# Kernel tuning notes

Measured on AMD Instinct MI355X. Metric: run time of the kernel, lower is better.

## Reference

```python
"""Two layers of a hybrid bidirectional encoder trunk applied to two request groups with shared weights.

Inputs:
  x_prompt (BATCH, SEQ, D_MODEL), x_sample (DEC_BATCH, DEC_SEQ, D_MODEL)
  per-layer weights stacked on a leading DEPTH axis.
Outputs:
  (y_prompt (BATCH, SEQ, D_MODEL), y_sample (DEC_BATCH, DEC_SEQ, D_MODEL))

Each layer: x + RMSNorm_post(W_o( sum_b sigmoid(m_b) * P_b(branch_b * silu(g_b)) )), where all
branch inputs, SiLU gates and merge gates come from ONE projection of RMSNorm_pre(x):
  A: 2-D neighbourhood attention on a (ROWS x GRID_W) token grid, window min(8,ROWS) x 16, clamped
     at borders, learned per-head 2-D relative position bias.
  B: FNet mixing: real part of the 2-D DFT over (positions, group channels) per channel group.
  C: Conformer convolution module: GLU -> centred depthwise conv (width 31) -> LayerNorm -> swish,
     with its final pointwise projection being the branch projection P_C.
"""
import jax, jax.numpy as jnp
from jax import lax
import numpy as np

D_MODEL = 1024
BATCH = 32
SEQ = 2048
DEPTH = 2
DEC_BATCH = 4
DEC_SEQ = 8192

GRID_W = 64
WIN_R = 8
WIN_C = 16
NA_HEADS = 8
NA_HEAD_DIM = 64
NA_WIDTH = NA_HEADS * NA_HEAD_DIM
FT_GROUPS = 4
FT_GROUP_DIM = 64
FT_WIDTH = FT_GROUPS * FT_GROUP_DIM
CV_WIDTH = 256
CV_KERNEL = 31
NORM_EPS = 1e-6
NEG_INF = -1e30
SPLIT_SIZES = (NA_WIDTH, NA_WIDTH, NA_WIDTH, NA_WIDTH,
               FT_WIDTH, FT_WIDTH,
               CV_WIDTH, CV_WIDTH, CV_WIDTH,
               D_MODEL, D_MODEL, D_MODEL)
D_IN = sum(SPLIT_SIZES)


def rms_norm(x, g):
    x32 = x.astype(jnp.float32)
    y = x32 * lax.rsqrt(jnp.mean(x32 * x32, axis=-1, keepdims=True) + NORM_EPS)
    return (y * g.astype(jnp.float32)).astype(x.dtype)


def layer_norm(x, g, b):
    x32 = x.astype(jnp.float32)
    mu = jnp.mean(x32, axis=-1, keepdims=True)
    xc = x32 - mu
    var = jnp.mean(xc * xc, axis=-1, keepdims=True)
    y = xc * lax.rsqrt(var + NORM_EPS) * g.astype(jnp.float32) + b.astype(jnp.float32)
    return y.astype(x.dtype)


def neighbourhood_attention(q, k, v, rel_pos_bias):
    b, l = q.shape[0], q.shape[1]
    rows = l // GRID_W
    wr = min(WIN_R, rows)
    qg = q.reshape(b, rows, GRID_W, NA_HEADS, NA_HEAD_DIM) * (NA_HEAD_DIM ** -0.5)
    kg = k.reshape(b, rows, GRID_W, NA_HEADS, NA_HEAD_DIM)
    vg = v.reshape(b, rows, GRID_W, NA_HEADS, NA_HEAD_DIM)
    col = jnp.arange(GRID_W)
    c_start = jnp.clip(col - WIN_C // 2, 0, GRID_W - WIN_C)
    col_valid = (col[None, :] >= c_start[:, None]) & (col[None, :] < c_start[:, None] + WIN_C)
    dc_idx = jnp.clip(col[None, :] - col[:, None] + WIN_C - 1, 0, 2 * WIN_C - 2)
    bias_c = rel_pos_bias[:, :, dc_idx]

    def row_block(r):
        r_start = jnp.clip(r - wr // 2, 0, rows - wr)
        k_blk = lax.dynamic_slice_in_dim(kg, r_start, wr, axis=1)
        v_blk = lax.dynamic_slice_in_dim(vg, r_start, wr, axis=1)
        q_row = lax.dynamic_index_in_dim(qg, r, axis=1, keepdims=False)
        dr_idx = r_start + jnp.arange(wr) - r + WIN_R - 1
        bias = jnp.take(bias_c, dr_idx, axis=1).transpose(0, 2, 1, 3)
        s = jnp.einsum('bqhd,bikhd->bhqik', q_row, k_blk).astype(jnp.float32)
        s = s + bias[None].astype(jnp.float32)
        s = jnp.where(col_valid[None, None, :, None, :], s, NEG_INF)
        p = jax.nn.softmax(s.reshape(b, NA_HEADS, GRID_W, wr * GRID_W), axis=-1)
        p = p.reshape(b, NA_HEADS, GRID_W, wr, GRID_W).astype(v.dtype)
        return jnp.einsum('bhqik,bikhd->bqhd', p, v_blk)

    out = lax.map(row_block, jnp.arange(rows))
    return out.transpose(1, 0, 2, 3, 4).reshape(b, l, NA_WIDTH)


def fourier_mix(u):
    b, l, _ = u.shape
    ug = u.reshape(b, l, FT_GROUPS, FT_GROUP_DIM).astype(jnp.float32)
    f = jnp.fft.fft2(ug, axes=(1, 3), norm="ortho").real
    return f.reshape(b, l, FT_WIDTH).astype(u.dtype)


def conformer_conv(u_val, u_glu_gate, dw_w, dw_b, ln_g, ln_b):
    h = u_val * jax.nn.sigmoid(u_glu_gate)
    h = lax.conv_general_dilated(
        h, dw_w.astype(h.dtype)[:, None, :], window_strides=(1,),
        padding=[(CV_KERNEL // 2, CV_KERNEL // 2)],
        dimension_numbers=('NWC', 'WIO', 'NWC'), feature_group_count=CV_WIDTH) + dw_b
    return jax.nn.silu(layer_norm(h, ln_g, ln_b))


def encoder_layer(x, pre_g, post_g, w_in, rpb, dw_w, dw_b, cn_g, cn_b, w_a, w_b, w_c, w_o):
    b, l, _ = x.shape
    h = rms_norm(x, pre_g)
    z = h @ w_in
    split_pts = np.cumsum(SPLIT_SIZES)[:-1].tolist()
    (q, k, v, gate_a, u_b, gate_b, c_val, c_glu, gate_c,
     merge_a, merge_b, merge_c) = jnp.split(z, split_pts, axis=-1)
    heads = lambda t: t.reshape(b, l, NA_HEADS, NA_HEAD_DIM)
    y_a = neighbourhood_attention(heads(q), heads(k), heads(v), rpb) * jax.nn.silu(gate_a)
    y_b = fourier_mix(u_b) * jax.nn.silu(gate_b)
    y_c = conformer_conv(c_val, c_glu, dw_w, dw_b, cn_g, cn_b) * jax.nn.silu(gate_c)
    merged = (jax.nn.sigmoid(merge_a) * (y_a @ w_a)
              + jax.nn.sigmoid(merge_b) * (y_b @ w_b)
              + jax.nn.sigmoid(merge_c) * (y_c @ w_c))
    return x + rms_norm(merged @ w_o, post_g)


def setup_inputs(seed: int = 0) -> dict:
    key = jax.random.key(seed)
    ks = jax.random.split(key, 16)
    f32 = jnp.float32
    nrm = lambda k, shape, scale: (jax.random.normal(k, shape, f32) * scale).astype(f32)
    return {
        "x_prompt": nrm(ks[0], (BATCH, SEQ, D_MODEL), 1.0),
        "x_sample": nrm(ks[1], (DEC_BATCH, DEC_SEQ, D_MODEL), 1.0),
        "pre_norm_g": 1.0 + nrm(ks[2], (DEPTH, D_MODEL), 0.05),
        "post_norm_g": 1.0 + nrm(ks[3], (DEPTH, D_MODEL), 0.05),
        "w_in": nrm(ks[4], (DEPTH, D_MODEL, D_IN), D_MODEL ** -0.5),
        "rel_pos_bias": nrm(ks[5], (DEPTH, NA_HEADS, 2 * WIN_R - 1, 2 * WIN_C - 1), 0.5),
        "c_dw_w": nrm(ks[6], (DEPTH, CV_KERNEL, CV_WIDTH), CV_KERNEL ** -0.5),
        "c_dw_b": nrm(ks[7], (DEPTH, CV_WIDTH), 0.02),
        "c_norm_g": 1.0 + nrm(ks[8], (DEPTH, CV_WIDTH), 0.05),
        "c_norm_b": nrm(ks[9], (DEPTH, CV_WIDTH), 0.02),
        "w_a_out": nrm(ks[10], (DEPTH, NA_WIDTH, D_MODEL), NA_WIDTH ** -0.5),
        "w_b_out": nrm(ks[11], (DEPTH, FT_WIDTH, D_MODEL), FT_WIDTH ** -0.5),
        "w_c_out": nrm(ks[12], (DEPTH, CV_WIDTH, D_MODEL), CV_WIDTH ** -0.5),
        "w_o": nrm(ks[13], (DEPTH, D_MODEL, D_MODEL), D_MODEL ** -0.5),
    }


def reference(x_prompt, x_sample, pre_norm_g, post_norm_g, w_in, rel_pos_bias, c_dw_w, c_dw_b,
              c_norm_g, c_norm_b, w_a_out, w_b_out, w_c_out, w_o):
    y_prompt = x_prompt
    y_sample = x_sample
    for i in range(DEPTH):
        params = (pre_norm_g[i], post_norm_g[i], w_in[i], rel_pos_bias[i], c_dw_w[i], c_dw_b[i],
                  c_norm_g[i], c_norm_b[i], w_a_out[i], w_b_out[i], w_c_out[i], w_o[i])
        y_prompt = encoder_layer(y_prompt, *params)
        y_sample = encoder_layer(y_sample, *params)
    return (y_prompt, y_sample)
```

## Files before the change

kernel.hip:

```cpp
#include <hip/hip_runtime.h>
#include <hip/hip_cooperative_groups.h>
#include <cstdio>
#include <cstdint>
namespace cg = cooperative_groups;

#ifndef MK_ONE_LAUNCH
#define MK_ONE_LAUNCH 1
#endif

#ifndef PH_MASK
#define PH_MASK 0xFFFF
#endif
#define PHON(k) (((PH_MASK) >> (k)) & 1)
#define LAS __attribute__((address_space(3)))
typedef unsigned short bf16_t;
typedef short bf16x8 __attribute__((ext_vector_type(8)));
typedef short s16x4 __attribute__((ext_vector_type(4)));
typedef float f32x4 __attribute__((ext_vector_type(4)));
typedef unsigned u32x4 __attribute__((ext_vector_type(4)));
typedef unsigned u32x2 __attribute__((ext_vector_type(2)));

constexpr int DM = 1024;
constexpr int MP = 65536;
constexpr int MTOK = 98304;
// ... 256 lines not shown
#define EPI_COLS8_BEGIN  _Pragma("unroll") for (int bj = 0; bj < 2; ++bj) { const int col = bj * HALF + wc * 32 + 8 * fq; const f32x4 v0 = acc[ai][bj][m][0], v1 = acc[ai][bj][m][1];

struct EpiG1 {
    const float* rs; bf16_t* ZM; bf16_t* ZT;
    __device__ __forceinline__ void operator()(const f32x4 (&acc)[2][2][4][2], const Unit& u, int wr, int wc, int fr, int fq) const {
        const int pn = u.pn;
        if (pn >= 4 && pn < 6) {
            const int d0 = (pn - 4) * 256;
            EPI_ROWS_BEGIN
            EPI_COLS_BEGIN
                GAS bf16_t* d = (GAS bf16_t*)ZT + ((size_t)(row >> 6) * 512 + d0 + col) * 64 + (row & 63);
                const unsigned w0 = pk2(v[0], v[1]), w1 = pk2(v[2], v[3]);
                d[0] = (bf16_t)w0; d[64] = (bf16_t)(w0 >> 16); d[128] = (bf16_t)w1; d[192] = (bf16_t)(w1 >> 16);
            EPI_END
        } else if (pn >= 6 && pn < 8) {
            const int j0 = (pn - 6) * 256;
            EPI_ROWS_BEGIN
            EPI_COLS_BEGIN
                GAS bf16_t* d = (GAS bf16_t*)ZT + (size_t)MTOK * 512 + ((size_t)(row >> 9) * 512 + j0 + col) * 512 + (row & 511);
                const unsigned w0 = pk2(v[0], v[1]), w1 = pk2(v[2], v[3]);
                d[0] = (bf16_t)w0; d[512] = (bf16_t)(w0 >> 16); d[1024] = (bf16_t)w1; d[1536] = (bf16_t)(w1 >> 16);
            EPI_END
        } else {
            const int cm = (pn < 4 ? pn : pn - 4) * 256;
            EPI_ROWS_BEGIN
            EPI_COLS8_BEGIN
                u32x4 w; w.x = pk2(v0[0], v0[1]); w.y = pk2(v0[2], v0[3]); w.z = pk2(v1[0], v1[1]); w.w = pk2(v1[2], v1[3]);
                *(GAS u32x4*)((GAS bf16_t*)ZM + (size_t)row * ZMW + cm + col) = w;
            EPI_END
        }
    }
};
struct EpiDFT {
    bf16_t* Y;
    __device__ __forceinline__ void operator()(const f32x4 (&acc)[2][2][4][2], const Unit& u, int wr, int wc, int fr, int fq) const {
        int tok0, R, q;
        if (u.pm < 128) { tok0 = (u.pm >> 2) * 2048; R = 4; q = u.pm & 3; } else { const int t = u.pm - 128; tok0 = MP + (t >> 4) * 8192; R = 16; q = t & 15; }
        EPI_ROWS_BEGIN const int p = row - u.pm * BM;
        EPI_COLS_BEGIN
            const int k0 = u.pn * BM + col;
            GAS bf16_t* d = (GAS bf16_t*)Y + (size_t)(tok0 + R * k0 + q) * DM + 512 + p;
            const unsigned w0 = pk2(v[0], v[1]), w1 = pk2(v[2], v[3]);
            d[0] = (bf16_t)w0; d[(size_t)R * DM] = (bf16_t)(w0 >> 16); d[(size_t)2 * R * DM] = (bf16_t)w1; d[(size_t)3 * R * DM] = (bf16_t)(w1 >> 16);
        EPI_END
    }
};
struct EpiG2 {
    const float* rs; bf16_t* Y;
    __device__ __forceinline__ void operator()(const f32x4 (&acc)[2][2][4][2], const Unit& u, int wr, int wc, int fr, int fq) const {
        EPI_ROWS_BEGIN
        EPI_COLS8_BEGIN
            GAS u32x4* p = (GAS u32x4*)((GAS bf16_t*)Y + (size_t)row * DM + u.pn * BM + col);
            const u32x4 y = *p; u32x4 w;
            w.x = pk2(bflo(y.x) * siluf_(v0[0]), bfhi(y.x) * siluf_(v0[1])); w.y = pk2(bflo(y.y) * siluf_(v0[2]), bfhi(y.y) * siluf_(v0[3]));
            w.z = pk2(bflo(y.z) * siluf_(v1[0]), bfhi(y.z) * siluf_(v1[1])); w.w = pk2(bflo(y.w) * siluf_(v1[2]), bfhi(y.w) * siluf_(v1[3]));
            *p = w;
        EPI_END
    }
};
struct ProgG34 {
    StaticOrder S; const bf16_t* Y; const bf16_t* XB; const char* wsb; const bf16_t* WM; int layer;
    __device__ __forceinline__ bool next(int i, UnitX& u) const { Unit t; if (!S.next(i / 6, t)) return false; u.pm = t.pm; u.pn = t.pn; u.seg = i % 6; return true; }
    __device__ __forceinline__ void desc(const UnitX& u, const char*& A, const char*& B, int& lda, int& ldb, int& nt) const {
        const int b = u.seg >> 1; lda = DM;
        if (u.seg & 1) { A = (const char*)(XB + (size_t)u.pm * BM * DM); B = (const char*)(WM + (size_t)b * DM * DM + (size_t)u.pn * BM * DM); ldb = DM; nt = DM / BK; }
        else { const int kb = (b == 0) ? 512 : 256, ac = (b == 0) ? 0 : (b == 1 ? 512 : 768);
            const size_t woff = (size_t)((b == 0) ? 26 : 27 + b) * MiB + (size_t)layer * ((b == 0) ? MiB : MiB / 2);
            const bf16_t* w = (const bf16_t*)(wsb + woff);
            A = (const char*)(Y + (size_t)u.pm * BM * DM + ac); B = (const char*)(w + (size_t)u.pn * BM * kb); ldb = kb; nt = kb / BK; }
    }
};
struct EpiG34 {
    const float* rs; bf16_t* PT; bf16_t* MT; bf16_t* MG;
    __device__ __forceinline__ void operator()(const f32x4 (&acc)[2][2][4][2], const UnitX& u, int wr, int wc, int fr_, int fq_) const {
        int fr = fr_, fq = fq_; asm volatile("" : "+v"(fr), "+v"(fq));
        if ((u.seg & 1) == 0) {
            EPI_ROWS_BEGIN
            EPI_COLS8_BEGIN
                u32x4 w; w.x = pk2(v0[0], v0[1]); w.y = pk2(v0[2], v0[3]); w.z = pk2(v1[0], v1[1]); w.w = pk2(v1[2], v1[3]);
                *(GAS u32x4*)(PT + (size_t)(row - u.pm * BM) * 256 + col) = w;
            EPI_END
        } else {
            const int mode = u.seg >> 1;
            EPI_ROWS_BEGIN
            EPI_COLS8_BEGIN
                const size_t toff = (size_t)(row - u.pm * BM) * 256 + col;
                const u32x4 pv = *(const GAS u32x4*)(PT + toff);
                float r0 = bflo(pv.x) * sigmoidf_(v0[0]), r1 = bfhi(pv.x) * sigmoidf_(v0[1]), r2 = bflo(pv.y) * sigmoidf_(v0[2]), r3 = bfhi(pv.y) * sigmoidf_(v0[3]);
                float r4 = bflo(pv.z) * sigmoidf_(v1[0]), r5 = bfhi(pv.z) * sigmoidf_(v1[1]), r6 = bflo(pv.w) * sigmoidf_(v1[2]), r7 = bfhi(pv.w) * sigmoidf_(v1[3]);
                if (mode) { const u32x4 mv = *(const GAS u32x4*)(MT + toff); r0 += bflo(mv.x); r1 += bfhi(mv.x); r2 += bflo(mv.y); r3 += bfhi(mv.y); r4 += bflo(mv.z); r5 += bfhi(mv.z); r6 += bflo(mv.w); r7 += bfhi(mv.w); }
                u32x4 w; w.x = pk2(r0, r1); w.y = pk2(r2, r3); w.z = pk2(r4, r5); w.w = pk2(r6, r7);
                if (mode == 2) *(GAS u32x4*)(MG + (size_t)row * DM + u.pn * BM + col) = w; else *(GAS u32x4*)(MT + toff) = w;
            EPI_END
        }
    }
};
struct EpiG5 {
    bf16_t* O; float* ss;
    __device__ __forceinline__ void operator()(const f32x4 (&acc)[2][2][4][2], const Unit& u, int wr, int wc, int fr, int fq) const {
        EPI_ROWS_BEGIN float q = 0.f;
        EPI_COLS8_BEGIN
            u32x4 w; w.x = pk2(v0[0], v0[1]); w.y = pk2(v0[2], v0[3]); w.z = pk2(v1[0], v1[1]); w.w = pk2(v1[2], v1[3]);
            *(GAS u32x4*)((GAS bf16_t*)O + (size_t)row * DM + u.pn * BM + col) = w;
            q += ((v0[0] * v0[0] + v0[1] * v0[1]) + (v0[2] * v0[2] + v0[3] * v0[3])) + ((v1[0] * v1[0] + v1[1] * v1[1]) + (v1[2] * v1[2] + v1[3] * v1[3]));
        }
            q += __shfl_xor(q, 16); q += __shfl_xor(q, 32);
            if (fq == 0) atomicAdd(ss + row, q);
        }
    }
};
}

__device__ __forceinline__ void transpose_item(const float* W, int K, int pitch, int c0, int ncols, bf16_t* WT, int row_off, const float* g, float scale, LAS float* scr, int item, int lane) {
    const int nblk = ncols / 32, kb = item / nblk, nb = item % nblk, k0 = 64 * kb, n0 = 32 * nb;
#pragma unroll 8
    for (int i = 0; i < 32; ++i) { const int kk = 2 * i + (lane >> 5); float w = W[(size_t)(k0 + kk) * pitch + c0 + n0 + (lane & 31)] * scale; if (g) w *= g[k0 + kk]; scr[kk * 33 + (lane & 31)] = w; }
    LDS_WAIT(); asm volatile("" ::: "memory");
    const int c = lane & 7;
#pragma unroll
    for (int j = 0; j < 4; ++j) { const int n = (lane >> 3) + 8 * j; const LAS float* s = scr + (8 * c) * 33 + n;
        u32x4 o; o.x = pk2(s[0 * 33], s[1 * 33]); o.y = pk2(s[2 * 33], s[3 * 33]); o.z = pk2(s[4 * 33], s[5 * 33]); o.w = pk2(s[6 * 33], s[7 * 33]);
        *(u32x4*)(WT + (size_t)(row_off + n0 + n) * K + k0 + 8 * c) = o; }
    LDS_WAIT(); asm volatile("" ::: "memory");
}

struct Args { const float* in[14]; float* out; unsigned char* ws; int ph_lo, ph_hi; };

__device__ __forceinline__ void grid_row_info(int gr, int& seqbase, int& r, int& nrows) {
    if (gr < 1024) { seqbase = (gr >> 5) << 11; r = gr & 31; nrows = 32; } else { const int g2 = gr - 1024; seqbase = MP + ((g2 >> 7) << 13); r = g2 & 127; nrows = 128; }
}

constexpr int AT_KSLOT = 9216, AT_VSLOT = 8704, AT_VOFF = 73728, AT_BOFF = 143360;
__device__ __forceinline__ void attn_fill_issue(const GAS bf16_t* ZM, const GAS bf16_t* ZT, int tok0, int head, int tid, u32x4& kreg, u32x4& vreg) {
    kreg = *(const GAS u32x4*)(ZM + (size_t)(tok0 + (tid >> 3)) * ZMW + 512 + head * 64 + (tid & 7) * 8);
    vreg = *(const GAS u32x4*)(ZT + ((size_t)(tok0 >> 6) * 512 + head * 64) * 64 + tid * 8);
}
__device__ __forceinline__ void attn_fill_write(LAS unsigned char* lds, int slot, int tid, const u32x4 kreg, const u32x4 vreg) {
    *(LAS u32x4*)(lds + slot * AT_KSLOT + (tid >> 3) * 144 + (tid & 7) * 16) = kreg;
    LAS u32x2* vp = (LAS u32x2*)(lds + AT_VOFF + slot * AT_VSLOT + (tid >> 3) * 136 + (tid & 7) * 16);
    u32x2 a; a.x = vreg.x; a.y = vreg.y; u32x2 b; b.x = vreg.z; b.y = vreg.w;
    vp[0] = a; vp[1] = b;
}
__device__ __forceinline__ void attn_row_lds(LAS unsigned char* lds, int seqbase, int r, int rs, int head, int lane, int wave, const bf16x8 bq0, const bf16x8 bq1, GAS bf16_t* Y, const float (&bc)[64]) {
    const int g = wave & 3, dh = wave >> 2;
    const int qi = lane & 15, h4 = lane >> 4;
    const int cs = (g == 0) ? 0 : (g == 1) ? 8 : (g == 2) ? 24 : 32;
    const int qc = 16 * g + qi;
    const int qtok = seqbase + r * 64 + qc;
    int cst = qc - 8; cst = cst < 0 ? 0 : cst; cst = cst > 48 ? 48 : cst;
    f32x4 S[16];
    float mx = -3.0e38f;
#pragma unroll
    for (int t = 0; t < 16; ++t) {
        const int kr = t >> 1, hf = t & 1;
        const int slot = (rs + kr) & 7;
        const LAS unsigned char* kp = lds + slot * AT_KSLOT + (cs + 16 * hf + qi) * 144 + h4 * 16;
        const bf16x8 ak0 = *(const LAS bf16x8*)kp, ak1 = *(const LAS bf16x8*)(kp + 64);
        f32x4 s = {0.f, 0.f, 0.f, 0.f};
        s = __builtin_amdgcn_mfma_f32_16x16x32_bf16(ak0, bq0, s, 0, 0, 0);
        s = __builtin_amdgcn_mfma_f32_16x16x32_bf16(ak1, bq1, s, 0, 0, 0);
#pragma unroll
        for (int e = 0; e < 4; ++e) { const float val = s[e] + bc[t * 4 + e]; s[e] = val; mx = fmaxf(mx, val); }
        S[t] = s;
    }
    mx = fmaxf(mx, __shfl_xor(mx, 16)); mx = fmaxf(mx, __shfl_xor(mx, 32));
    float sum = 0.f;
    bf16x8 pf[8];
#pragma unroll
    for (int kr = 0; kr < 8; ++kr) {
        const f32x4 a = S[kr * 2], b = S[kr * 2 + 1];
        const float p0 = __expf(a[0] - mx), p1 = __expf(a[1] - mx), p2 = __expf(a[2] - mx), p3 = __expf(a[3] - mx);
        const float p4 = __expf(b[0] - mx), p5 = __expf(b[1] - mx), p6 = __expf(b[2] - mx), p7 = __expf(b[3] - mx);
        sum += ((p0 + p1) + (p2 + p3)) + ((p4 + p5) + (p6 + p7));
        u32x4 w; w.x = pk2(p0, p1); w.y = pk2(p2, p3); w.z = pk2(p4, p5); w.w = pk2(p6, p7);
        pf[kr] = __builtin_bit_cast(bf16x8, w);
    }
    sum += __shfl_xor(sum, 16); sum += __shfl_xor(sum, 32);
    const float inv = 1.0f / sum;
    GAS bf16_t* yp = Y + (size_t)qtok * DM + head * 64 + 4 * h4;
#pragma unroll
    for (int dti = 0; dti < 2; ++dti) {
        const int dt = 2 * dh + dti;
        f32x4 o = {0.f, 0.f, 0.f, 0.f};
#pragma unroll
        for (int kr = 0; kr < 8; ++kr) {
            const int slot = (rs + kr) & 7;
            const LAS unsigned char* vp = lds + AT_VOFF + slot * AT_VSLOT + (dt * 16 + qi) * 136 + (cs + 4 * h4) * 2;
            const u32x2 lo = *(const LAS u32x2*)vp, hi = *(const LAS u32x2*)(vp + 32);
            u32x4 w; w.x = lo.x; w.y = lo.y; w.z = hi.x; w.w = hi.y;
            o = __builtin_amdgcn_mfma_f32_16x16x32_bf16(__builtin_bit_cast(bf16x8, w), pf[kr], o, 0, 0, 0);
        }
        u32x2 w; w.x = pk2(o[0] * inv, o[1] * inv); w.y = pk2(o[2] * inv, o[3] * inv);
        *(GAS u32x2*)(yp + dt * 16) = w;
    }
}
__device__ __forceinline__ void attn_unit(LAS unsigned char* lds, int seqbase, int nrows, int ra, int rb, int head, int tid, int lane, int wave,
                                          const bf16_t* ZM_, const bf16_t* ZT_, bf16_t* Y_, const float* rpb) {
    const GAS bf16_t* ZM = (const GAS bf16_t*)ZM_; const GAS bf16_t* ZT = (const GAS bf16_t*)ZT_; GAS bf16_t* Y = (GAS bf16_t*)Y_;
    int rs = ra - 4; rs = rs < 0 ? 0 : rs; rs = rs > nrows - 8 ? nrows - 8 : rs;
    {   u32x4 kreg[8], vreg[8];
#pragma unroll
        for (int k = 0; k < 8; ++k) attn_fill_issue(ZM, ZT, seqbase + (rs + k) * 64, head, tid, kreg[k], vreg[k]);
        LAS float* bw = (LAS float*)(lds + AT_BOFF);
        if (tid < 465) bw[tid] = rpb[head * 465 + tid];
#pragma unroll
        for (int k = 0; k < 8; ++k) attn_fill_write(lds, (rs + k) & 7, tid, kreg[k], vreg[k]);
    }
    const GAS bf16_t* qbase = ZM + (size_t)(seqbase + 16 * (wave & 3) + (lane & 15)) * ZMW + head * 64 + 8 * (lane >> 4);
    bf16x8 q0 = *(const GAS bf16x8*)(qbase + (size_t)ra * 64 * ZMW), q1 = *(const GAS bf16x8*)(qbase + (size_t)ra * 64 * ZMW + 32);
    __syncthreads();
    float bc[64]; int cdelta = 1000;
#pragma unroll
    for (int i = 0; i < 64; ++i) bc[i] = 0.f;
#pragma unroll 1
    for (int r = ra; r < rb; ++r) {
        if (rs - r != cdelta) {
            cdelta = rs - r;
            const LAS float* bias = (const LAS float*)(lds + AT_BOFF);
            const int g_ = wave & 3, qi_ = lane & 15, h4_ = lane >> 4, cs_ = (g_ == 0) ? 0 : (g_ == 1) ? 8 : (g_ == 2) ? 24 : 32, qc_ = 16 * g_ + qi_;
            int cst_ = qc_ - 8; cst_ = cst_ < 0 ? 0 : cst_; cst_ = cst_ > 48 ? 48 : cst_;
#pragma unroll
            for (int t = 0; t < 16; ++t)
#pragma unroll
                for (int e = 0; e < 4; ++e) {
                    const int kc = cs_ + 16 * (t & 1) + 4 * h4_ + e; int dc = kc - qc_ + 15; dc = dc < 0 ? 0 : dc; dc = dc > 30 ? 30 : dc;
                    const float b = bias[(cdelta + (t >> 1) + 7) * 31 + dc];
                    bc[t * 4 + e] = ((kc >= cst_) && (kc < cst_ + 16)) ? b : -1.0e30f;
                }
        }
        const int rq = (r + 1 < rb) ? r + 1 : r;
        const bf16x8 nq0 = *(const GAS bf16x8*)(qbase + (size_t)rq * 64 * ZMW), nq1 = *(const GAS bf16x8*)(qbase + (size_t)rq * 64 * ZMW + 32);
        int rsn = r + 1 - 4; rsn = rsn < 0 ? 0 : rsn; rsn = rsn > nrows - 8 ? nrows - 8 : rsn;
        const bool adv = (r + 1 < rb) && (rsn != rs);
        u32x4 kreg = {0u, 0u, 0u, 0u}, vreg = {0u, 0u, 0u, 0u};
        if (adv) attn_fill_issue(ZM, ZT, seqbase + (rsn + 7) * 64, head, tid, kreg, vreg);
        attn_row_lds(lds, seqbase, r, rs, head, lane, wave, q0, q1, Y, bc);
        __syncthreads();
        if (adv) attn_fill_write(lds, (rsn + 7) & 7, tid, kreg, vreg);
        __syncthreads();
        rs = rsn; q0 = nq0; q1 = nq1;
    }
}

template <int R>
__device__ __forceinline__ void butterfly_unit(int tok0, int rowbase  , int p, int lp, const bf16_t* ZT, bf16_t* YQ) {
    constexpr int L = 512 * R;
    const bf16_t* zre = ZT + (size_t)MTOK * 512 + ((size_t)(tok0 >> 9) * 512 + p) * 512 + lp;
    const bf16_t* zim = zre + 256 * 512;
    float xr[R], xi[R];
#pragma unroll
    for (int s = 0; s < R; ++s) { xr[s] = bf2f(zre[(size_t)s * 512 * 512]); xi[s] = bf2f(zim[(size_t)s * 512 * 512]); }
    const float scale = rsqrtf(64.0f * (float)L);
#pragma unroll 1
    for (int q = 0; q < R; ++q) {
        float wr_, wi_; sincospif(-2.0f * (float)q / (float)R, &wi_, &wr_);
        float yr = xr[R - 1], yi = xi[R - 1];
#pragma unroll
        for (int s = R - 2; s >= 0; --s) { const float tr = yr * wr_ - yi * wi_ + xr[s], ti = yr * wi_ + yi * wr_ + xi[s]; yr = tr; yi = ti; }
        float tr_, ti_; sincospif(-2.0f * (float)(q * lp) / (float)L, &ti_, &tr_);
        const float orr = (yr * tr_ - yi * ti_) * scale, oi = (yr * ti_ + yi * tr_) * scale;
        bf16_t* d = YQ + (size_t)(rowbase + q * 256) * 1024 + lp;
        d[0] = (bf16_t)f2bf(orr); d[512] = (bf16_t)f2bf(oi);
    }
}

__global__ void __launch_bounds__(NWAVES * 64, 2) fwd_kernel(Args args) {
    extern __shared__ __attribute__((aligned(16))) unsigned char lds_raw[];
    LAS unsigned char* lds = (LAS unsigned char*)lds_raw;
    const int G = gridDim.x, bx = blockIdx.x;
    for (int ph = args.ph_lo; ph < args.ph_hi; ++ph) {
        if (ph > args.ph_lo) { cg::this_grid().sync(); }
        int tid = threadIdx.x; asm volatile("" : "+v"(tid));
        const int lane = tid & 63, wave = __builtin_amdgcn_readfirstlane(tid >> 6);
        const int gw = bx * NWAVES + wave, NGW = G * NWAVES;
        unsigned char* ws = args.ws; asm volatile("" : "+s"(ws));
        const float* x_prompt = args.in[0]; const float* x_sample = args.in[1];
        float* out = args.out;
        bf16_t* XB = (bf16_t*)(ws + WS_XB); bf16_t* OB = XB;
        bf16_t* ZM = (bf16_t*)(ws + WS_ZM); bf16_t* PB = ZM;
        bf16_t* ZT = (bf16_t*)(ws + WS_ZT); bf16_t* MG = ZT;
        bf16_t* YQ = (bf16_t*)(ws + WS_YQ);
        bf16_t* Y = (bf16_t*)(ws + WS_Y);
        bf16_t* TT = (bf16_t*)(ws + WS_T);
        float* RS = (float*)(ws + WS_RS); float* SS = (float*)(ws + WS_SS);
        const int layer = (ph == 0) ? 0 : (ph - 1) / 7;
        const int sub = (ph == 0) ? -1 : (ph - 1) % 7;
        const bf16_t* WIN = (const bf16_t*)(ws + WS_WIN) + (size_t)layer * NG1 * DM;
        const bf16_t* WG = (const bf16_t*)(ws + WS_WG) + (size_t)layer * DM * DM;
        const bf16_t* WM = (const bf16_t*)(ws + WS_WM) + (size_t)layer * 3072 * DM;
        const bf16_t* WA = (const bf16_t*)(ws + WS_WA) + (size_t)layer * DM * 512;
        const bf16_t* WB = (const bf16_t*)(ws + WS_WB) + (size_t)layer * DM * 256;
        const bf16_t* WC = (const bf16_t*)(ws + WS_WC) + (size_t)layer * DM * 256;
        const bf16_t* WO = (const bf16_t*)(ws + WS_WO) + (size_t)layer * DM * DM;

        if (PHON(0) && ph == 0) {
            LAS float* scr = (LAS float*)(lds + wave * 16384);
            for (int l = 0; l < 2; ++l) {
                const float* w_in = args.in[4] + (size_t)l * DM * DIN;
                const float* gpre = args.in[2] + l * DM;
                bf16_t* win = (bf16_t*)(ws + WS_WIN) + (size_t)l * NG1 * DM;
                bf16_t* wg = (bf16_t*)(ws + WS_WG) + (size_t)l * DM * DM;
                bf16_t* wm = (bf16_t*)(ws + WS_WM) + (size_t)l * 3072 * DM;
                for (int job = 0; job < 7; ++job) {
                    int c0, nc, ro; bf16_t* dst; float sc = 1.f;
                    switch (job) {
                        case 0: c0 = 0; nc = 512; dst = win; ro = 0; sc = 0.125f; break;
                        case 1: c0 = 512; nc = 1024; dst = win; ro = 512; break;
                        case 2: c0 = 2560; nc = 512; dst = win; ro = 2048; break;
                        case 3: c0 = 1536; nc = 512; dst = wg; ro = 0; break;
                        case 4: c0 = 2304; nc = 256; dst = wg; ro = 512; break;
                        case 5: c0 = 3072; nc = 256; dst = wg; ro = 768; break;
                        default: c0 = 3328; nc = 3072; dst = wm; ro = 0; break;
                    }
                    const int nitems = (DM / 64) * (nc / 32);
                    for (int it = gw; it < nitems; it += NGW) transpose_item(w_in, DM, DIN, c0, nc, dst, ro, gpre, sc, scr, it, lane);
                }
                {   const int ni = (512 / 64) * (DM / 32);
                    for (int it = gw; it < ni; it += NGW) transpose_item(args.in[10] + (size_t)l * 512 * DM, 512, DM, 0, DM, (bf16_t*)(ws + WS_WA) + (size_t)l * DM * 512, 0, nullptr, 1.f, scr, it, lane); }
                {   const int ni = (256 / 64) * (DM / 32);
                    for (int it = gw; it < ni; it += NGW) transpose_item(args.in[11] + (size_t)l * 256 * DM, 256, DM, 0, DM, (bf16_t*)(ws + WS_WB) + (size_t)l * DM * 256, 0, nullptr, 1.f, scr, it, lane);
                    for (int it = gw; it < ni; it += NGW) transpose_item(args.in[12] + (size_t)l * 256 * DM, 256, DM, 0, DM, (bf16_t*)(ws + WS_WC) + (size_t)l * DM * 256, 0, nullptr, 1.f, scr, it, lane); }
                {   const int ni = (DM / 64) * (DM / 32);
                    for (int it = gw; it < ni; it += NGW) transpose_item(args.in[13] + (size_t)l * DM * DM, DM, DM, 0, DM, (bf16_t*)(ws + WS_WO) + (size_t)l * DM * DM, 0, nullptr, 1.f, scr, it, lane); }
                LAS float* ctab = (LAS float*)(lds + 131072);
                if (l == 0) { if (tid < 64) { float sn, cs; sincospif((float)tid * (1.0f / 32.0f), &sn, &cs); ctab[tid] = cs; ctab[64 + tid] = sn; } __syncthreads(); }
                for (int idx = bx * 512 + tid; idx < DM * 256; idx += G * 512) {
                    const int k = idx >> 8, p = idx & 255, grp = p >> 6, mm = p & 63;
                    const f32x4* wrow = (const f32x4*)(w_in + (size_t)k * DIN + 2048 + grp * 64);
                    float are = 0.f, aim = 0.f;
#pragma unroll 4
                    for (int c4 = 0; c4 < 16; ++c4) { const f32x4 w = wrow[c4];
#pragma unroll
                        for (int e = 0; e < 4; ++e) { const int t = (mm * (4 * c4 + e)) & 63; are += w[e] * ctab[t]; aim -= w[e] * ctab[64 + t]; } }
                    const float gk = gpre[k];
                    win[(size_t)(1536 + p) * DM + k] = (bf16_t)f2bf(are * gk);
                    win[(size_t)(1536 + 256 + p) * DM + k] = (bf16_t)f2bf(aim * gk);
                }
            }
            for (int idx = bx * 512 + tid; idx < 512 * 512; idx += G * 512) {
                const int kp = idx >> 9, lp = idx & 511; float sn, cs; sincospif((float)((kp * lp) & 511) * (1.0f / 256.0f), &sn, &cs);
                TT[(size_t)kp * 1024 + lp] = (bf16_t)f2bf(cs); TT[(size_t)kp * 1024 + 512 + lp] = (bf16_t)f2bf(sn);
            }
        }
        if (PHON(1) && (ph == 0 || sub == 6)) {
            const int mode = (ph == 0) ? 0 : (layer == 0 ? 1 : 2);
            const float* gpost = args.in[3] + layer * DM;
            for (int m = gw; m < MTOK; m += NGW) {
                const float* xin = (mode == 2) ? (out + (size_t)m * DM) : ((m < MP) ? x_prompt + (size_t)m * DM : x_sample + (size_t)(m - MP) * DM);
                const f32x4* xr = (const f32x4*)xin + lane;
                f32x4 v[4];
#pragma unroll
                for (int j = 0; j < 4; ++j) v[j] = xr[64 * j];
                if (mode != 0) {
                    const float rq = rsqrtf(SS[m] * (1.0f / DM) + EPS);
                    const u32x2* orow = (const u32x2*)(OB + (size_t)m * DM) + lane;
#pragma unroll
                    for (int j = 0; j < 4; ++j) { const u32x2 ov = orow[64 * j]; const f32x4 gp = *((const f32x4*)gpost + lane + 64 * j);
                        v[j][0] += bflo(ov.x) * rq * gp[0]; v[j][1] += bfhi(ov.x) * rq * gp[1]; v[j][2] += bflo(ov.y) * rq * gp[2]; v[j][3] += bfhi(ov.y) * rq * gp[3]; }
                    f32x4* orow2 = (f32x4*)(out + (size_t)m * DM) + lane;
#pragma unroll
                    for (int j = 0; j < 4; ++j) orow2[64 * j] = v[j];
                }
                if (mode != 2) {
                    float s = 0.f;
#pragma unroll
                    for (int j = 0; j < 4; ++j) s += (v[j][0] * v[j][0] + v[j][1] * v[j][1]) + (v[j][2] * v[j][2] + v[j][3] * v[j][3]);
                    s = wave_sum(s);
                    const float rsv = rsqrtf(s * (1.0f / DM) + EPS);
                    u32x2* o8 = (u32x2*)(XB + (size_t)m * DM) + lane;
#pragma unroll
                    for (int j = 0; j < 4; ++j) { u32x2 w; w.x = pk2(v[j][0] * rsv, v[j][1] * rsv); w.y = pk2(v[j][2] * rsv, v[j][3] * rsv); o8[64 * j] = w; }
                    if (lane == 0) { SS[m] = 0.f; }
                }
            }
        } else if (PHON(2) && sub == 0) {
            pg8::Gemm g{XB, WIN, MTOK, NG1, DM, DM, DM}; pg8::StaticOrder S; S.init(MTOK, NG1, G, bx);
            pg8::EpiG1 E{RS, ZM, ZT};
            pg8::gemm_phase<pg8::EpiG1, pg8::StaticOrder, true>(lds, g, S, E);
        } else if (sub == 1) {
            if (PHON(3)) {
                const float* rpb = args.in[5] + (size_t)layer * 8 * 15 * 31;
                for (int un = bx; un < 512; un += G) {
                    if (un < 256) attn_unit(lds, (un >> 3) * 2048, 32, 0, 32, un & 7, tid, lane, wave, ZM, ZT, Y, rpb);
                    else { const int v = un - 256, st = v & 7; attn_unit(lds, MP + (v >> 6) * 8192, 128, st * 16, st * 16 + 16, (v >> 3) & 7, tid, lane, wave, ZM, ZT, Y, rpb); }
                }
            }
            if (PHON(4)) {
                LAS float* hbuf = (LAS float*)lds; LAS float* cbuf = (LAS float*)(lds + 65536);
                const float* dww = args.in[6] + (size_t)layer * 31 * 256; const float* dwb = args.in[7] + layer * 256;
                const float* lng = args.in[8] + layer * 256; const float* lnb = args.in[9] + layer * 256;
                const int c = tid & 255, half = tid >> 8;
                float w[31];
#pragma unroll
                for (int j = 0; j < 31; ++j) w[j] = dww[j * 256 + c];
                const float bc = dwb[c];
                const f32x4 lg = *((const f32x4*)lng + lane), lb = *((const f32x4*)lnb + lane);
                u32x4 pa[4], pb[4];
#define CONV_ISSUE(cu_) do { const int t0g_ = (cu_) * 32; \
                    int sbeg_, send_; if (t0g_ < MP) { sbeg_ = t0g_ & ~2047; send_ = sbeg_ + 2048; } else { sbeg_ = MP + ((t0g_ - MP) & ~8191); send_ = sbeg_ + 8192; } \
                    _Pragma("unroll") for (int k = 0; k < 4; ++k) { \
                        const int it = tid + k * 512, i = it >> 5, c8 = (it & 31) * 8; const int tok = t0g_ - 15 + i; \
                        pa[k] = (u32x4){0u, 0u, 0u, 0u}; pb[k] = (u32x4){0u, 0u, 0u, 0u}; \
                        if (it < 62 * 32 && tok >= sbeg_ && tok < send_) { pa[k] = *(const GAS u32x4*)((const GAS bf16_t*)ZM + (size_t)tok * ZMW + 1024 + c8); pb[k] = *(const GAS u32x4*)((const GAS bf16_t*)ZM + (size_t)tok * ZMW + 1280 + c8); } \
                    } } while (0)
                for (int cu = bx; cu < MTOK / 32; cu += G) {
                    const int t0g = cu * 32;
                    CONV_ISSUE(cu);
#pragma unroll
                    for (int k = 0; k < 4; ++k) {
                        const int it = tid + k * 512, i = it >> 5, c8 = (it & 31) * 8;
                        if (it < 62 * 32) {
                            const u32x4 a = pa[k], b = pb[k]; f32x4 h0, h1;
                            h0[0] = bflo(a.x) * sigmoidf_(bflo(b.x)); h0[1] = bfhi(a.x) * sigmoidf_(bfhi(b.x)); h0[2] = bflo(a.y) * sigmoidf_(bflo(b.y)); h0[3] = bfhi(a.y) * sigmoidf_(bfhi(b.y));
                            h1[0] = bflo(a.z) * sigmoidf_(bflo(b.z)); h1[1] = bfhi(a.z) * sigmoidf_(bfhi(b.z)); h1[2] = bflo(a.w) * sigmoidf_(bflo(b.w)); h1[3] = bfhi(a.w) * sigmoidf_(bfhi(b.w));
                            *(LAS f32x4*)(hbuf + i * 256 + c8) = h0; *(LAS f32x4*)(hbuf + i * 256 + c8 + 4) = h1;
                        }
                    }
                    __syncthreads();
                    {   float hv[46];
#pragma unroll
                        for (int i = 0; i < 46; ++i) hv[i] = hbuf[(half * 16 + i) * 256 + c];
#pragma unroll
                        for (int tt = 0; tt < 16; ++tt) {
                            float a = bc;
#pragma unroll
                            for (int j = 0; j < 31; ++j) a += w[j] * hv[tt + j];
                            cbuf[(half * 16 + tt) * 256 + c] = a;
                        }
                    }
                    __syncthreads();
#pragma unroll 1
                    for (int tt = 0; tt < 4; ++tt) {
                        const int t = wave * 4 + tt;
                        const f32x4 xv = *(const LAS f32x4*)(cbuf + t * 256 + 4 * lane);
                        const float mean = wave_sum((xv[0] + xv[1]) + (xv[2] + xv[3])) * (1.0f / 256.0f);
                        const f32x4 d = xv - mean;
                        const float var = wave_sum((d[0] * d[0] + d[1] * d[1]) + (d[2] * d[2] + d[3] * d[3])) * (1.0f / 256.0f);
                        const float rstd = rsqrtf(var + EPS);
                        const float y0 = siluf_(d[0] * rstd * lg[0] + lb[0]), y1 = siluf_(d[1] * rstd * lg[1] + lb[1]), y2 = siluf_(d[2] * rstd * lg[2] + lb[2]), y3 = siluf_(d[3] * rstd * lg[3] + lb[3]);
                        u32x2 wv; wv.x = pk2(y0, y1); wv.y = pk2(y2, y3);
                        *(GAS u32x2*)((GAS bf16_t*)Y + (size_t)(t0g + t) * DM + 768 + 4 * lane) = wv;
                    }
                }
            }
            if (PHON(5)) {
                for (int un = bx; un < 32 * 256; un += G) { const int seq = un >> 8, p = un & 255; butterfly_unit<4>(seq * 2048, seq * 1024 + p, p, tid, ZT, YQ); }
                for (int un = bx; un < 4 * 256; un += G) { const int seq = un >> 8, p = un & 255; butterfly_unit<16>(MP + seq * 8192, 32768 + seq * 4096 + p, p, tid, ZT, YQ); }
            }
        } else if (PHON(6) && sub == 2) {
            pg8::Gemm g{YQ, TT, NYQ, 512, 1024, 1024, 1024}; pg8::StaticOrder S; S.init(NYQ, 512, G, bx);
            pg8::EpiDFT E{Y};
            pg8::gemm_phase<pg8::EpiDFT, pg8::StaticOrder, true>(lds, g, S, E);
        } else if (PHON(7) && sub == 3) {
            pg8::Gemm g{XB, WG, MTOK, DM, DM, DM, DM}; pg8::StaticOrder S; S.init(MTOK, DM, G, bx);
            pg8::EpiG2 E{RS, Y};
            pg8::gemm_phase<pg8::EpiG2, pg8::StaticOrder, true>(lds, g, S, E);
        } else if (sub == 4) {
            pg8::ProgG34 PG; PG.S.init(MTOK, DM, G, bx); PG.Y = Y; PG.XB = XB; PG.wsb = (const char*)ws; PG.WM = WM; PG.layer = layer;
            pg8::EpiG34 EG{RS, PB + (size_t)bx * 65536, PB + (size_t)(256 + bx) * 65536, MG};
            pg8::gemm_multi<pg8::EpiG34, pg8::ProgG34>(lds, PG, EG);
        } else if (PHON(10) && sub == 5) {
            pg8::Gemm g{MG, WO, MTOK, DM, DM, DM, DM}; pg8::StaticOrder S; S.init(MTOK, DM, G, bx);
            pg8::EpiG5 E{OB, SS};
            pg8::gemm_phase<pg8::EpiG5, pg8::StaticOrder, true>(lds, g, S, E);
        }
    }
}

extern "C" void kernel_launch(void* const* d_in, const int* in_sizes, int n_in, void* d_out, int out_size, void* d_ws, size_t ws_size, hipStream_t stream) {
    static int grid = 0;
    if (grid == 0) {
        if (n_in != 14 || ws_size < WS_END) { fprintf(stderr, "kernel_launch: bad inputs (n_in %d, ws %zu < %zu)\n", n_in, ws_size, (size_t)WS_END); grid = -1; return; }
        int dev = 0, cus = 0, per_cu = 0;
        hipGetDevice(&dev); hipDeviceGetAttribute(&cus, hipDeviceAttributeMultiprocessorCount, dev);
        if (hipFuncSetAttribute((const void*)fwd_kernel, hipFuncAttributeMaxDynamicSharedMemorySize, LDS_BYTES) != hipSuccess) { fprintf(stderr, "hipFuncSetAttribute failed\n"); grid = -1; return; }
        hipOccupancyMaxActiveBlocksPerMultiprocessor(&per_cu, (const void*)fwd_kernel, NWAVES * 64, LDS_BYTES);
        (void)hipGetLastError();
        if (per_cu < 1) { fprintf(stderr, "occupancy query says 0 blocks per CU\n"); }
        grid = cus;
    }
    if (grid < 0) return;
    Args a{};
    for (int i = 0; i < 14; ++i) a.in[i] = (const float*)d_in[i];
    a.out = (float*)d_out; a.ws = (unsigned char*)d_ws;
#if MK_ONE_LAUNCH
    a.ph_lo = 0; a.ph_hi = 15;
    void* kargs[] = {&a};
    hipError_t e = hipLaunchCooperativeKernel((const void*)fwd_kernel, dim3(grid), dim3(NWAVES * 64), kargs, LDS_BYTES, stream);
    if (e != hipSuccess) fprintf(stderr, "cooperative launch failed: %s (grid %d)\n", hipGetErrorString(e), grid);
#else
    for (int ph = 0; ph < 15; ++ph) {
        a.ph_lo = ph; a.ph_hi = ph + 1;
        hipLaunchKernelGGL(fwd_kernel, dim3(grid), dim3(NWAVES * 64), LDS_BYTES, stream, a);
    }
#endif
}
```

Baseline: 5.945 ms.

## Batch loads ahead of compute in epilogue, attention, conv and radix-4 FFT butterflies

Several independent changes. The gated merge epilogue now loads all partial tiles before computing, with scheduling barriers so the loads overlap. The attention row loop batches K and V LDS reads ahead of the MFMAs, packs the bias into bf16 pairs to cut register use, swaps __syncthreads for an LDS wait plus s_barrier, and uses a fast reciprocal. The DFT butterfly stage replaces a Horner loop with per-call sincos by radix-4 and radix-16 FFTs with precomputed twiddles over several units per block, and the conv loader clamps addresses with masking instead of branching on bounds. Risks include higher register pressure and small precision changes from bf16-packed bias and the approximate reciprocal.

```diff
diff --git a/kernel.hip b/kernel.hip
--- a/kernel.hip
+++ b/kernel.hip
@@ -362,16 +362,40 @@
             EPI_END
         } else {
             const int mode = u.seg >> 1;
-            EPI_ROWS_BEGIN
-            EPI_COLS8_BEGIN
-                const size_t toff = (size_t)(row - u.pm * BM) * 256 + col;
-                const u32x4 pv = *(const GAS u32x4*)(PT + toff);
-                float r0 = bflo(pv.x) * sigmoidf_(v0[0]), r1 = bfhi(pv.x) * sigmoidf_(v0[1]), r2 = bflo(pv.y) * sigmoidf_(v0[2]), r3 = bfhi(pv.y) * sigmoidf_(v0[3]);
-                float r4 = bflo(pv.z) * sigmoidf_(v1[0]), r5 = bfhi(pv.z) * sigmoidf_(v1[1]), r6 = bflo(pv.w) * sigmoidf_(v1[2]), r7 = bfhi(pv.w) * sigmoidf_(v1[3]);
-                if (mode) { const u32x4 mv = *(const GAS u32x4*)(MT + toff); r0 += bflo(mv.x); r1 += bfhi(mv.x); r2 += bflo(mv.y); r3 += bfhi(mv.y); r4 += bflo(mv.z); r5 += bfhi(mv.z); r6 += bflo(mv.w); r7 += bfhi(mv.w); }
-                u32x4 w; w.x = pk2(r0, r1); w.y = pk2(r2, r3); w.z = pk2(r4, r5); w.w = pk2(r6, r7);
-                if (mode == 2) *(GAS u32x4*)(MG + (size_t)row * DM + u.pn * BM + col) = w; else *(GAS u32x4*)(MT + toff) = w;
-            EPI_END
+            GAS bf16_t* dst = (mode == 2) ? (GAS bf16_t*)MG + (size_t)u.pm * BM * DM + u.pn * BM : (GAS bf16_t*)MT;
+            const int dld = (mode == 2) ? DM : 256;
+            const int rl0 = wr * 64 + fr, c0 = wc * 32 + 8 * fq;
+#pragma unroll
+            for (int ai = 0; ai < 2; ++ai) {
+                u32x4 pv[4][2], mv[4][2];
+#pragma unroll
+                for (int m = 0; m < 4; ++m)
+#pragma unroll
+                    for (int bj = 0; bj < 2; ++bj) pv[m][bj] = *(const GAS u32x4*)(PT + (size_t)(ai * HALF + rl0 + m * 16) * 256 + bj * HALF + c0);
+                if (mode != 0) {
+#pragma unroll
+                    for (int m = 0; m < 4; ++m)
+#pragma unroll
+                        for (int bj = 0; bj < 2; ++bj) mv[m][bj] = *(const GAS u32x4*)(MT + (size_t)(ai * HALF + rl0 + m * 16) * 256 + bj * HALF + c0);
+                } else {
+#pragma unroll
+                    for (int m = 0; m < 4; ++m)
+#pragma unroll
+                        for (int bj = 0; bj < 2; ++bj) mv[m][bj] = (u32x4){0u, 0u, 0u, 0u};
+                }
+                __builtin_amdgcn_sched_barrier(0);
+#pragma unroll
+                for (int m = 0; m < 4; ++m)
+#pragma unroll
+                    for (int bj = 0; bj < 2; ++bj) {
+                        const f32x4 v0 = acc[ai][bj][m][0], v1 = acc[ai][bj][m][1]; const u32x4 p = pv[m][bj], q = mv[m][bj];
+                        const float r0 = bflo(q.x) + bflo(p.x) * sigmoidf_(v0[0]), r1 = bfhi(q.x) + bfhi(p.x) * sigmoidf_(v0[1]), r2 = bflo(q.y) + bflo(p.y) * sigmoidf_(v0[2]), r3 = bfhi(q.y) + bfhi(p.y) * sigmoidf_(v0[3]);
+                        const float r4 = bflo(q.z) + bflo(p.z) * sigmoidf_(v1[0]), r5 = bfhi(q.z) + bfhi(p.z) * sigmoidf_(v1[1]), r6 = bflo(q.w) + bflo(p.w) * sigmoidf_(v1[2]), r7 = bfhi(q.w) + bfhi(p.w) * sigmoidf_(v1[3]);
+                        u32x4 w; w.x = pk2(r0, r1); w.y = pk2(r2, r3); w.z = pk2(r4, r5); w.w = pk2(r6, r7);
+                        *(GAS u32x4*)(dst + (size_t)(ai * HALF + rl0 + m * 16) * dld + bj * HALF + c0) = w;
+                    }
+                __builtin_amdgcn_sched_barrier(0);
+            }
         }
     }
 };
@@ -421,28 +445,47 @@
     u32x2 a; a.x = vreg.x; a.y = vreg.y; u32x2 b; b.x = vreg.z; b.y = vreg.w;
     vp[0] = a; vp[1] = b;
 }
-__device__ __forceinline__ void attn_row_lds(LAS unsigned char* lds, int seqbase, int r, int rs, int head, int lane, int wave, const bf16x8 bq0, const bf16x8 bq1, GAS bf16_t* Y, const float (&bc)[64]) {
+__device__ __forceinline__ void attn_row_lds(LAS unsigned char* lds, int seqbase, int r, int rs, int head, int lane, int wave, const bf16x8 bq0, const bf16x8 bq1, GAS bf16_t* Y, const unsigned (&bcp)[32]) {
     const int g = wave & 3, dh = wave >> 2;
     const int qi = lane & 15, h4 = lane >> 4;
     const int cs = (g == 0) ? 0 : (g == 1) ? 8 : (g == 2) ? 24 : 32;
     const int qc = 16 * g + qi;
     const int qtok = seqbase + r * 64 + qc;
-    int cst = qc - 8; cst = cst < 0 ? 0 : cst; cst = cst > 48 ? 48 : cst;
     f32x4 S[16];
     float mx = -3.0e38f;
 #pragma unroll
-    for (int t = 0; t < 16; ++t) {
-        const int kr = t >> 1, hf = t & 1;
-        const int slot = (rs + kr) & 7;
-        const LAS unsigned char* kp = lds + slot * AT_KSLOT + (cs + 16 * hf + qi) * 144 + h4 * 16;
-        const bf16x8 ak0 = *(const LAS bf16x8*)kp, ak1 = *(const LAS bf16x8*)(kp + 64);
-        f32x4 s = {0.f, 0.f, 0.f, 0.f};
-        s = __builtin_amdgcn_mfma_f32_16x16x32_bf16(ak0, bq0, s, 0, 0, 0);
-        s = __builtin_amdgcn_mfma_f32_16x16x32_bf16(ak1, bq1, s, 0, 0, 0);
-#pragma unroll
-        for (int e = 0; e < 4; ++e) { const float val = s[e] + bc[t * 4 + e]; s[e] = val; mx = fmaxf(mx, val); }
-        S[t] = s;
-    }
+    for (int hb = 0; hb < 2; ++hb) {
+        bf16x8 ak[8][2];
+#pragma unroll
+        for (int tt = 0; tt < 8; ++tt) {
+            const int t = hb * 8 + tt, kr = t >> 1, hf = t & 1;
+            const int slot = (rs + kr) & 7;
+            const LAS unsigned char* kp = lds + slot * AT_KSLOT + (cs + 16 * hf + qi) * 144 + h4 * 16;
+            ak[tt][0] = *(const LAS bf16x8*)kp; ak[tt][1] = *(const LAS bf16x8*)(kp + 64);
+        }
+        __builtin_amdgcn_sched_barrier(0);
+#pragma unroll
+        for (int tt = 0; tt < 8; ++tt) {
+            const int t = hb * 8 + tt;
+            f32x4 s = {0.f, 0.f, 0.f, 0.f};
+            s = __builtin_amdgcn_mfma_f32_16x16x32_bf16(ak[tt][0], bq0, s, 0, 0, 0);
+            s = __builtin_amdgcn_mfma_f32_16x16x32_bf16(ak[tt][1], bq1, s, 0, 0, 0);
+            s[0] += bflo(bcp[2 * t]); s[1] += bfhi(bcp[2 * t]); s[2] += bflo(bcp[2 * t + 1]); s[3] += bfhi(bcp[2 * t + 1]);
+            mx = fmaxf(mx, fmaxf(fmaxf(s[0], s[1]), fmaxf(s[2], s[3])));
+            S[t] = s;
+        }
+        __builtin_amdgcn_sched_barrier(0);
+    }
+    u32x2 vf[2][8][2];
+#pragma unroll
+    for (int dti = 0; dti < 2; ++dti)
+#pragma unroll
+        for (int kr = 0; kr < 8; ++kr) {
+            const int slot = (rs + kr) & 7;
+            const LAS unsigned char* vp = lds + AT_VOFF + slot * AT_VSLOT + ((2 * dh + dti) * 16 + qi) * 136 + (cs + 4 * h4) * 2;
+            vf[dti][kr][0] = *(const LAS u32x2*)vp; vf[dti][kr][1] = *(const LAS u32x2*)(vp + 32);
+        }
+    __builtin_amdgcn_sched_barrier(0);
     mx = fmaxf(mx, __shfl_xor(mx, 16)); mx = fmaxf(mx, __shfl_xor(mx, 32));
     float sum = 0.f;
     bf16x8 pf[8];
@@ -456,7 +499,7 @@
         pf[kr] = __builtin_bit_cast(bf16x8, w);
     }
     sum += __shfl_xor(sum, 16); sum += __shfl_xor(sum, 32);
-    const float inv = 1.0f / sum;
+    const float inv = __builtin_amdgcn_rcpf(sum);
     GAS bf16_t* yp = Y + (size_t)qtok * DM + head * 64 + 4 * h4;
 #pragma unroll
     for (int dti = 0; dti < 2; ++dti) {
@@ -464,10 +507,7 @@
         f32x4 o = {0.f, 0.f, 0.f, 0.f};
 #pragma unroll
         for (int kr = 0; kr < 8; ++kr) {
-            const int slot = (rs + kr) & 7;
-            const LAS unsigned char* vp = lds + AT_VOFF + slot * AT_VSLOT + (dt * 16 + qi) * 136 + (cs + 4 * h4) * 2;
-            const u32x2 lo = *(const LAS u32x2*)vp, hi = *(const LAS u32x2*)(vp + 32);
-            u32x4 w; w.x = lo.x; w.y = lo.y; w.z = hi.x; w.w = hi.y;
+            u32x4 w; w.x = vf[dti][kr][0].x; w.y = vf[dti][kr][0].y; w.z = vf[dti][kr][1].x; w.w = vf[dti][kr][1].y;
             o = __builtin_amdgcn_mfma_f32_16x16x32_bf16(__builtin_bit_cast(bf16x8, w), pf[kr], o, 0, 0, 0);
         }
         u32x2 w; w.x = pk2(o[0] * inv, o[1] * inv); w.y = pk2(o[2] * inv, o[3] * inv);
@@ -489,9 +529,9 @@
     const GAS bf16_t* qbase = ZM + (size_t)(seqbase + 16 * (wave & 3) + (lane & 15)) * ZMW + head * 64 + 8 * (lane >> 4);
     bf16x8 q0 = *(const GAS bf16x8*)(qbase + (size_t)ra * 64 * ZMW), q1 = *(const GAS bf16x8*)(qbase + (size_t)ra * 64 * ZMW + 32);
     __syncthreads();
-    float bc[64]; int cdelta = 1000;
-#pragma unroll
-    for (int i = 0; i < 64; ++i) bc[i] = 0.f;
+    unsigned bcp[32]; int cdelta = 1000;
+#pragma unroll
+    for (int i = 0; i < 32; ++i) bcp[i] = 0u;
 #pragma unroll 1
     for (int r = ra; r < rb; ++r) {
         if (rs - r != cdelta) {
@@ -500,13 +540,16 @@
             const int g_ = wave & 3, qi_ = lane & 15, h4_ = lane >> 4, cs_ = (g_ == 0) ? 0 : (g_ == 1) ? 8 : (g_ == 2) ? 24 : 32, qc_ = 16 * g_ + qi_;
             int cst_ = qc_ - 8; cst_ = cst_ < 0 ? 0 : cst_; cst_ = cst_ > 48 ? 48 : cst_;
 #pragma unroll
-            for (int t = 0; t < 16; ++t)
+            for (int t = 0; t < 16; ++t) {
+                float bv[4];
 #pragma unroll
                 for (int e = 0; e < 4; ++e) {
                     const int kc = cs_ + 16 * (t & 1) + 4 * h4_ + e; int dc = kc - qc_ + 15; dc = dc < 0 ? 0 : dc; dc = dc > 30 ? 30 : dc;
                     const float b = bias[(cdelta + (t >> 1) + 7) * 31 + dc];
-                    bc[t * 4 + e] = ((kc >= cst_) && (kc < cst_ + 16)) ? b : -1.0e30f;
+                    bv[e] = ((kc >= cst_) && (kc < cst_ + 16)) ? b : -1.0e30f;
                 }
+                bcp[2 * t] = pk2(bv[0], bv[1]); bcp[2 * t + 1] = pk2(bv[2], bv[3]);
+            }
         }
         const int rq = (r + 1 < rb) ? r + 1 : r;
         const bf16x8 nq0 = *(const GAS bf16x8*)(qbase + (size_t)rq * 64 * ZMW), nq1 = *(const GAS bf16x8*)(qbase + (size_t)rq * 64 * ZMW + 32);
@@ -514,33 +557,50 @@
         const bool adv = (r + 1 < rb) && (rsn != rs);
         u32x4 kreg = {0u, 0u, 0u, 0u}, vreg = {0u, 0u, 0u, 0u};
         if (adv) attn_fill_issue(ZM, ZT, seqbase + (rsn + 7) * 64, head, tid, kreg, vreg);
-        attn_row_lds(lds, seqbase, r, rs, head, lane, wave, q0, q1, Y, bc);
-        __syncthreads();
+        attn_row_lds(lds, seqbase, r, rs, head, lane, wave, q0, q1, Y, bcp);
+        LDS_WAIT(); __builtin_amdgcn_s_barrier(); asm volatile("" ::: "memory");
         if (adv) attn_fill_write(lds, (rsn + 7) & 7, tid, kreg, vreg);
-        __syncthreads();
+        LDS_WAIT(); __builtin_amdgcn_s_barrier(); asm volatile("" ::: "memory");
         rs = rsn; q0 = nq0; q1 = nq1;
     }
 }
 
-template <int R>
-__device__ __forceinline__ void butterfly_unit(int tok0, int rowbase  , int p, int lp, const bf16_t* ZT, bf16_t* YQ) {
-    constexpr int L = 512 * R;
-    const bf16_t* zre = ZT + (size_t)MTOK * 512 + ((size_t)(tok0 >> 9) * 512 + p) * 512 + lp;
-    const bf16_t* zim = zre + 256 * 512;
-    float xr[R], xi[R];
-#pragma unroll
-    for (int s = 0; s < R; ++s) { xr[s] = bf2f(zre[(size_t)s * 512 * 512]); xi[s] = bf2f(zim[(size_t)s * 512 * 512]); }
-    const float scale = rsqrtf(64.0f * (float)L);
-#pragma unroll 1
-    for (int q = 0; q < R; ++q) {
-        float wr_, wi_; sincospif(-2.0f * (float)q / (float)R, &wi_, &wr_);
-        float yr = xr[R - 1], yi = xi[R - 1];
-#pragma unroll
-        for (int s = R - 2; s >= 0; --s) { const float tr = yr * wr_ - yi * wi_ + xr[s], ti = yr * wi_ + yi * wr_ + xi[s]; yr = tr; yi = ti; }
-        float tr_, ti_; sincospif(-2.0f * (float)(q * lp) / (float)L, &ti_, &tr_);
-        const float orr = (yr * tr_ - yi * ti_) * scale, oi = (yr * ti_ + yi * tr_) * scale;
-        bf16_t* d = YQ + (size_t)(rowbase + q * 256) * 1024 + lp;
-        d[0] = (bf16_t)f2bf(orr); d[512] = (bf16_t)f2bf(oi);
+#define DFT4(r0, i0, r1, i1, r2, i2, r3, i3) do { \
+    const float ar_ = r0 + r2, ai_ = i0 + i2, br_ = r0 - r2, bi_ = i0 - i2, cr_ = r1 + r3, ci_ = i1 + i3, dr_ = r1 - r3, di_ = i1 - i3; \
+    r0 = ar_ + cr_; i0 = ai_ + ci_; r1 = br_ + di_; i1 = bi_ - dr_; r2 = ar_ - cr_; i2 = ai_ - ci_; r3 = br_ - di_; i3 = bi_ + dr_; } while (0)
+template <int R, int NU>
+__device__ __forceinline__ void butterfly_unit(int tok0, int rowbase  , int p0, int lp, const bf16_t* ZT_, bf16_t* YQ_, const float (&twr)[R], const float (&twi)[R]) {
+    const GAS bf16_t* zre = (const GAS bf16_t*)ZT_ + (size_t)MTOK * 512 + ((size_t)(tok0 >> 9) * 512 + p0) * 512 + lp;
+    const GAS bf16_t* zim = zre + 256 * 512;
+    float xr[NU][R], xi[NU][R];
+#pragma unroll
+    for (int u = 0; u < NU; ++u)
+#pragma unroll
+        for (int s = 0; s < R; ++s) { xr[u][s] = bf2f(zre[(size_t)s * 512 * 512 + u * 512]); xi[u][s] = bf2f(zim[(size_t)s * 512 * 512 + u * 512]); }
+#pragma unroll
+    for (int u = 0; u < NU; ++u) {
+        if constexpr (R == 4) {
+            DFT4(xr[u][0], xi[u][0], xr[u][1], xi[u][1], xr[u][2], xi[u][2], xr[u][3], xi[u][3]);
+        } else {
+#pragma unroll
+            for (int b = 0; b < 4; ++b) DFT4(xr[u][b], xi[u][b], xr[u][4 + b], xi[u][4 + b], xr[u][8 + b], xi[u][8 + b], xr[u][12 + b], xi[u][12 + b]);
+            constexpr float WR[10] = {1.f, 0.9238795325f, 0.7071067812f, 0.3826834324f, 0.f, 0.f, -0.7071067812f, 0.f, 0.f, -0.9238795325f};
+            constexpr float WI[10] = {0.f, -0.3826834324f, -0.7071067812f, -0.9238795325f, -1.f, 0.f, -0.7071067812f, 0.f, 0.f, 0.3826834324f};
+#pragma unroll
+            for (int c = 1; c < 4; ++c)
+#pragma unroll
+                for (int b = 1; b < 4; ++b) { const float wr_ = WR[c * b], wi_ = WI[c * b]; const float tr = xr[u][4 * c + b] * wr_ - xi[u][4 * c + b] * wi_, ti = xr[u][4 * c + b] * wi_ + xi[u][4 * c + b] * wr_; xr[u][4 * c + b] = tr; xi[u][4 * c + b] = ti; }
+#pragma unroll
+            for (int c = 0; c < 4; ++c) DFT4(xr[u][4 * c], xi[u][4 * c], xr[u][4 * c + 1], xi[u][4 * c + 1], xr[u][4 * c + 2], xi[u][4 * c + 2], xr[u][4 * c + 3], xi[u][4 * c + 3]);
+        }
+        GAS bf16_t* d0 = (GAS bf16_t*)YQ_ + (size_t)(rowbase + u) * 1024 + lp;
+#pragma unroll
+        for (int q = 0; q < R; ++q) {
+            const int sl = (R == 16) ? 4 * (q & 3) + (q >> 2) : q;
+            const float orr = xr[u][sl] * twr[q] - xi[u][sl] * twi[q], oi = xr[u][sl] * twi[q] + xi[u][sl] * twr[q];
+            GAS bf16_t* d = d0 + (size_t)q * 256 * 1024;
+            d[0] = (bf16_t)f2bf(orr); d[512] = (bf16_t)f2bf(oi);
+        }
     }
 }
 
@@ -680,8 +740,10 @@
                     int sbeg_, send_; if (t0g_ < MP) { sbeg_ = t0g_ & ~2047; send_ = sbeg_ + 2048; } else { sbeg_ = MP + ((t0g_ - MP) & ~8191); send_ = sbeg_ + 8192; } \
                     _Pragma("unroll") for (int k = 0; k < 4; ++k) { \
                         const int it = tid + k * 512, i = it >> 5, c8 = (it & 31) * 8; const int tok = t0g_ - 15 + i; \
-                        pa[k] = (u32x4){0u, 0u, 0u, 0u}; pb[k] = (u32x4){0u, 0u, 0u, 0u}; \
-                        if (it < 62 * 32 && tok >= sbeg_ && tok < send_) { pa[k] = *(const GAS u32x4*)((const GAS bf16_t*)ZM + (size_t)tok * ZMW + 1024 + c8); pb[k] = *(const GAS u32x4*)((const GAS bf16_t*)ZM + (size_t)tok * ZMW + 1280 + c8); } \
+                        int tokc = tok < sbeg_ ? sbeg_ : tok; tokc = tokc > send_ - 1 ? send_ - 1 : tokc;     \
+                        const u32x4 la_ = *(const GAS u32x4*)((const GAS bf16_t*)ZM + (size_t)tokc * ZMW + 1024 + c8), lb_ = *(const GAS u32x4*)((const GAS bf16_t*)ZM + (size_t)tokc * ZMW + 1280 + c8); \
+                        const unsigned keep_ = (tok >= sbeg_ && tok < send_) ? 0xffffffffu : 0u; \
+                        pa[k].x = la_.x & keep_; pa[k].y = la_.y & keep_; pa[k].z = la_.z & keep_; pa[k].w = la_.w & keep_; pb[k] = lb_; \
                     } } while (0)
                 for (int cu = bx; cu < MTOK / 32; cu += G) {
                     const int t0g = cu * 32;
@@ -709,7 +771,7 @@
                         }
                     }
                     __syncthreads();
-#pragma unroll 1
+#pragma unroll
                     for (int tt = 0; tt < 4; ++tt) {
                         const int t = wave * 4 + tt;
                         const f32x4 xv = *(const LAS f32x4*)(cbuf + t * 256 + 4 * lane);
@@ -724,8 +786,14 @@
                 }
             }
             if (PHON(5)) {
-                for (int un = bx; un < 32 * 256; un += G) { const int seq = un >> 8, p = un & 255; butterfly_unit<4>(seq * 2048, seq * 1024 + p, p, tid, ZT, YQ); }
-                for (int un = bx; un < 4 * 256; un += G) { const int seq = un >> 8, p = un & 255; butterfly_unit<16>(MP + seq * 8192, 32768 + seq * 4096 + p, p, tid, ZT, YQ); }
+                float t4r[4], t4i[4], t16r[16], t16i[16];
+                {   const float s4 = rsqrtf(64.0f * 2048.0f), s16 = rsqrtf(64.0f * 8192.0f);
+#pragma unroll
+                    for (int q = 0; q < 4; ++q) { float sn, cs; sincospif(-2.0f * (float)(q * tid) / 2048.0f, &sn, &cs); t4r[q] = cs * s4; t4i[q] = sn * s4; }
+#pragma unroll
+                    for (int q = 0; q < 16; ++q) { float sn, cs; sincospif(-2.0f * (float)(q * tid) / 8192.0f, &sn, &cs); t16r[q] = cs * s16; t16i[q] = sn * s16; } }
+                for (int un = bx; un < 32 * 64; un += G) { const int seq = un >> 6, p = (un & 63) * 4; butterfly_unit<4, 4>(seq * 2048, seq * 1024 + p, p, tid, ZT, YQ, t4r, t4i); }
+                for (int un = bx; un < 4 * 128; un += G) { const int seq = un >> 7, p = (un & 127) * 2; butterfly_unit<16, 2>(MP + seq * 8192, 32768 + seq * 4096 + p, p, tid, ZT, YQ, t16r, t16i); }
             }
         } else if (PHON(6) && sub == 2) {
             pg8::Gemm g{YQ, TT, NYQ, 512, 1024, 1024, 1024}; pg8::StaticOrder S; S.init(NYQ, 512, G, bx);
```

Result: no change. 5.911 ms (-0.6%).
